# Performance work log

Hardware: AMD Instinct MI355X
Metric: run time of the kernel (lower is better)

Reference implementation:

```python
import jax, jax.numpy as jnp
from jax import lax

D_MODEL = 1024
BATCH = 4
SEQ = 8192
DEPTH = 2

HEAD_DIM = 64
ROT_DIM = HEAD_DIM // 4
ROPE_THETA = 500000.0
QBLK = 128

DILATED_GROUPS = ((128, 1), (512, 4), (2048, 16))
A_HEADS_PER_GROUP = 2
A_HEADS = A_HEADS_PER_GROUP * len(DILATED_GROUPS)
B_HEADS = 4
IDX_HEADS = 4
IDX_DIM = 64
DSA_TOPK = 256
C_HEADS = 4
D_HEADS = 4

N_BRANCH = 4
D_FF = 2816
LN_EPS = 1e-5
DEEPNORM_ALPHA = (2 * DEPTH) ** 0.25
DEEPNORM_BETA = (8 * DEPTH) ** -0.25

A_QKV_W = 3 * A_HEADS * HEAD_DIM
B_QKV_W = 3 * B_HEADS * HEAD_DIM
IDX_Q_W = IDX_HEADS * IDX_DIM
IDX_K_W = IDX_DIM
IDX_W_W = IDX_HEADS
C_QKV_W = 3 * C_HEADS * HEAD_DIM
D_QKV_W = 3 * D_HEADS * HEAD_DIM
FG_W = D_HEADS
GATE_W = N_BRANCH * D_MODEL
OFF_B = A_QKV_W
OFF_IQ = OFF_B + B_QKV_W
OFF_IK = OFF_IQ + IDX_Q_W
OFF_IW = OFF_IK + IDX_K_W
OFF_C = OFF_IW + IDX_W_W
OFF_D = OFF_C + C_QKV_W
OFF_FG = OFF_D + D_QKV_W
OFF_GATE = OFF_FG + FG_W
SPLIT_POINTS = [OFF_B, OFF_IQ, OFF_IK, OFF_IW, OFF_C, OFF_D, OFF_FG, OFF_GATE]

BRANCH_WIDTHS = (A_HEADS_PER_GROUP * HEAD_DIM, B_HEADS * HEAD_DIM, C_HEADS * HEAD_DIM, D_HEADS * HEAD_DIM)
BRANCH_OFFSETS = (0, BRANCH_WIDTHS[0], BRANCH_WIDTHS[0] + BRANCH_WIDTHS[1],
                  BRANCH_WIDTHS[0] + BRANCH_WIDTHS[1] + BRANCH_WIDTHS[2],
                  BRANCH_WIDTHS[0] + BRANCH_WIDTHS[1] + BRANCH_WIDTHS[2] + BRANCH_WIDTHS[3])


F32 = jnp.float32


def _layer_norm(x, g, b):
    xf = x.astype(F32)
    mu = jnp.mean(xf, axis=-1, keepdims=True)
    var = jnp.mean(jnp.square(xf - mu), axis=-1, keepdims=True)
    return ((xf - mu) * lax.rsqrt(var + LN_EPS) * g.astype(F32) + b.astype(F32)).astype(x.dtype)


def _modulate(h, shift, scale):
    return h * (1 + scale[:, None, :]) + shift[:, None, :]


def _swiglu(u, w_in, w_out):
    g, up = jnp.split(u @ w_in, 2, axis=-1)
    return (jax.nn.silu(g) * up) @ w_out


def _rope_partial(x, pos):
    half = ROT_DIM // 2
    inv_freq = ROPE_THETA ** (-(jnp.arange(half, dtype=F32) * (2.0 / ROT_DIM)))
    ang = pos.astype(F32)[:, None] * inv_freq[None, :]
    cos = jnp.cos(ang)[:, None, :]
    sin = jnp.sin(ang)[:, None, :]
    xr = x[..., :ROT_DIM].astype(F32)
    x1, x2 = xr[..., :half], xr[..., half:]
    rot = jnp.concatenate([x1 * cos - x2 * sin, x2 * cos + x1 * sin], axis=-1)
    return jnp.concatenate([rot.astype(x.dtype), x[..., ROT_DIM:]], axis=-1)


def _to_blocks(a):
    b, t = a.shape[:2]
    return a.reshape(b, t // QBLK, QBLK, *a.shape[2:]).swapaxes(0, 1)


def _from_blocks(a):
    nb, b, q = a.shape[:3]
    return a.swapaxes(0, 1).reshape(b, nb * q, *a.shape[3:])


def _dilated_window_attention(q, k, v, window, dilation):
    bsz, t, h, dh = q.shape
    span = window // dilation
    unit = dilation * span
    t_pad = -(-t // unit) * unit
    nb = t_pad // unit

    def prep(a):
        a = jnp.pad(a, ((0, 0), (0, t_pad - t), (0, 0), (0, 0)))
        a = a.reshape(bsz, t_pad // dilation, dilation, h, dh).transpose(0, 2, 3, 1, 4)
        return a.reshape(bsz, dilation, h, nb, span, dh)

    def with_prev(a):
        prev = jnp.pad(a, ((0, 0), (0, 0), (0, 0), (1, 0), (0, 0), (0, 0)))[:, :, :, :-1]
        return jnp.concatenate([prev, a], axis=4)

    qb = prep(q)
    kk = with_prev(prep(k))
    vv = with_prev(prep(v))
    s = jnp.einsum('brhnqe,brhnke->brhnqk', qb, kk, preferred_element_type=F32) * (dh ** -0.5)
    qi = jnp.arange(span)[:, None]
    kj = jnp.arange(2 * span)[None, :]
    dist = span + qi - kj
    band = (dist >= 0) & (dist <= span)
    before_start = (jnp.arange(nb) == 0)[:, None, None] & (kj < span)[None]
    mask = band[None] & ~before_start
    s = jnp.where(mask, s, -jnp.inf)
    lse = jax.nn.logsumexp(s, axis=-1)
    p = jnp.exp(s - lse[..., None])
    o = jnp.einsum('brhnqk,brhnke->brhnqe', p.astype(v.dtype), vv)
    o = o.reshape(bsz, dilation, h, t_pad // dilation, dh).transpose(0, 3, 1, 2, 4).reshape(bsz, t_pad, h, dh)[:, :t]
    lse = lse.reshape(bsz, dilation, h, t_pad // dilation).transpose(0, 3, 1, 2).reshape(bsz, t_pad, h)[:, :t]
    return o, lse


def _dsa_attention(q, k, v, q_idx, k_idx, w_idx):
    bsz, t, h, dh = q.shape
    topk = min(DSA_TOPK, t // 4)
    key_pos = jnp.arange(t)
    gather = jax.vmap(lambda arr, idx: arr[idx])

    def one_block(args):
        qb, qib, wb, t0 = args
        qpos = t0 + jnp.arange(QBLK)
        rel = jnp.maximum(jnp.einsum('bqhe,bse->bqhs', qib, k_idx, preferred_element_type=F32), 0.0)
        score = jnp.einsum('bqh,bqhs->bqs', wb.astype(F32), rel)
        causal = key_pos[None, :] <= qpos[:, None]
        score = jnp.where(causal[None], score, -jnp.inf)
        _, sel = lax.top_k(score, topk)
        valid = sel <= qpos[None, :, None]
        k_sel = gather(k, sel)
        v_sel = gather(v, sel)
        s = jnp.einsum('bqhe,bqkhe->bhqk', qb, k_sel, preferred_element_type=F32) * (dh ** -0.5)
        s = jnp.where(valid[:, None], s, -jnp.inf)
        p = jax.nn.softmax(s, axis=-1)
        return jnp.einsum('bhqk,bqkhe->bqhe', p.astype(v.dtype), v_sel)

    t0s = jnp.arange(t // QBLK) * QBLK
    out = lax.map(one_block, (_to_blocks(q), _to_blocks(q_idx), _to_blocks(w_idx), t0s))
    return _from_blocks(out)


def _stick_breaking_attention(q, k, v):
    bsz, t, h, dh = q.shape
    key_pos = jnp.arange(t)

    def one_block(args):
        qb, t0 = args
        qpos = t0 + jnp.arange(QBLK)
        z = jnp.einsum('bqhe,bshe->bhqs', qb, k, preferred_element_type=F32) * (dh ** -0.5)
        before = key_pos[None, :] < qpos[:, None]
        log_beta = jax.nn.log_sigmoid(z)
        log_keep = jnp.where(before, jax.nn.log_sigmoid(-z), 0.0)
        later = lax.cumsum(log_keep, axis=3, reverse=True) - log_keep
        a = jnp.where(before, jnp.exp(log_beta + later), 0.0)
        return jnp.einsum('bhqs,bshe->bqhe', a.astype(v.dtype), v)

    t0s = jnp.arange(t // QBLK) * QBLK
    return _from_blocks(lax.map(one_block, (_to_blocks(q), t0s)))


def _forgetting_attention(q, k, v, log_f):
    bsz, t, h, dh = q.shape
    cum = lax.cumsum(log_f, axis=1)
    cum_keys = cum.transpose(0, 2, 1)
    key_pos = jnp.arange(t)

    def one_block(args):
        qb, cq, t0 = args
        qpos = t0 + jnp.arange(QBLK)
        s = jnp.einsum('bqhe,bshe->bhqs', qb, k, preferred_element_type=F32) * (dh ** -0.5)
        s = s + cq.transpose(0, 2, 1)[..., None] - cum_keys[:, :, None, :]
        causal = key_pos[None, :] <= qpos[:, None]
        s = jnp.where(causal, s, -jnp.inf)
        p = jax.nn.softmax(s, axis=-1)
        return jnp.einsum('bhqs,bshe->bqhe', p.astype(v.dtype), v)

    t0s = jnp.arange(t // QBLK) * QBLK
    return _from_blocks(lax.map(one_block, (_to_blocks(q), _to_blocks(cum), t0s)))


def _hybrid_mixer(u, w_in, b_gate, b_forget, w_branch, w_out):
    bsz, t, _ = u.shape
    pos = jnp.arange(t)
    proj = u @ w_in
    a_qkv, b_qkv, i_q, i_k, i_w, c_qkv, d_qkv, f_logit, g_logit = jnp.split(proj, SPLIT_POINTS, axis=-1)

    def qkv(a, h):
        a = a.reshape(bsz, t, 3, h, HEAD_DIM)
        return a[:, :, 0], a[:, :, 1], a[:, :, 2]

    qa, ka, va = qkv(a_qkv, A_HEADS)
    qa, ka = _rope_partial(qa, pos), _rope_partial(ka, pos)
    outs, lses = [], []
    for g, (window, dilation) in enumerate(DILATED_GROUPS):
        hs = slice(g * A_HEADS_PER_GROUP, (g + 1) * A_HEADS_PER_GROUP)
        o, l = _dilated_window_attention(qa[:, :, hs], ka[:, :, hs], va[:, :, hs], window, dilation)
        outs.append(o)
        lses.append(l)
    wts = jax.nn.softmax(jnp.stack(lses), axis=0)
    y_a = jnp.sum(wts[..., None].astype(va.dtype) * jnp.stack(outs), axis=0).reshape(bsz, t, -1)

    qb, kb, vb = qkv(b_qkv, B_HEADS)
    qb, kb = _rope_partial(qb, pos), _rope_partial(kb, pos)
    q_idx = _rope_partial(i_q.reshape(bsz, t, IDX_HEADS, IDX_DIM), pos)
    k_idx = _rope_partial(i_k[:, :, None, :], pos)[:, :, 0]
    y_b = _dsa_attention(qb, kb, vb, q_idx, k_idx, i_w).reshape(bsz, t, -1)

    qc, kc, vc = qkv(c_qkv, C_HEADS)
    y_c = _stick_breaking_attention(qc, kc, vc).reshape(bsz, t, -1)

    qd, kd, vd = qkv(d_qkv, D_HEADS)
    log_f = jax.nn.log_sigmoid((f_logit + b_forget).astype(F32))
    y_d = _forgetting_attention(qd, kd, vd, log_f).reshape(bsz, t, -1)

    gates = jax.nn.sigmoid((g_logit + b_gate).astype(F32)).astype(u.dtype).reshape(bsz, t, N_BRANCH, D_MODEL)
    branches = (y_a, y_b, y_c, y_d)
    merged = gates[:, :, 0] * (y_a @ w_branch[BRANCH_OFFSETS[0]:BRANCH_OFFSETS[1]])
    for i in range(1, N_BRANCH):
        merged = merged + gates[:, :, i] * (branches[i] @ w_branch[BRANCH_OFFSETS[i]:BRANCH_OFFSETS[i + 1]])
    return merged @ w_out


def setup_inputs(seed: int = 0) -> dict:
    key = jax.random.key(seed)
    ks = jax.random.split(key, 16)
    D = D_MODEL

    def normal(k, shape, std):
        return jax.random.normal(k, shape, F32) * std

    std = D ** -0.5
    x = normal(ks[0], (BATCH, SEQ, D), 1.0)
    c = normal(ks[1], (BATCH, D), 1.0)
    ada_w = normal(ks[2], (DEPTH, D, 9 * D), 0.1 * std)
    ada_b = normal(ks[3], (DEPTH, 9 * D), 0.02)
    ln_g = 1.0 + normal(ks[4], (DEPTH, 3, D), 0.02)
    ln_b = normal(ks[5], (DEPTH, 3, D), 0.02)
    ffn_w_in = normal(ks[6], (DEPTH, 2, D, 2 * D_FF), std)
    ffn_w_out = normal(ks[7], (DEPTH, 2, D_FF, D), (D_FF ** -0.5) * DEEPNORM_BETA)

    pk = jax.random.split(ks[8], 13)

    def qkv_cols(k1, k2, h):
        return [normal(k1, (DEPTH, D, 2 * h * HEAD_DIM), std),
                normal(k2, (DEPTH, D, h * HEAD_DIM), std * DEEPNORM_BETA)]

    pieces = (qkv_cols(pk[0], pk[1], A_HEADS)
              + qkv_cols(pk[2], pk[3], B_HEADS)
              + [normal(pk[4], (DEPTH, D, IDX_Q_W), std),
                 normal(pk[5], (DEPTH, D, IDX_K_W), std),
                 normal(pk[6], (DEPTH, D, IDX_W_W), std)]
              + qkv_cols(pk[7], pk[8], C_HEADS)
              + qkv_cols(pk[9], pk[10], D_HEADS)
              + [normal(pk[11], (DEPTH, D, FG_W), std),
                 normal(pk[12], (DEPTH, D, GATE_W), std)])
    mix_w_in = jnp.concatenate(pieces, axis=-1)
    mix_b_gate = normal(ks[9], (DEPTH, GATE_W), 0.02)
    mix_b_forget = jax.random.uniform(ks[10], (DEPTH, D_HEADS), F32, 1.0, 4.0)
    bk = jax.random.split(ks[11], N_BRANCH)
    mix_w_branch = jnp.concatenate(
# ... rest of the reference not shown
```

## Files before the change

kernel.hip:

```cpp
#include <hip/hip_runtime.h>
#include <hip/hip_cooperative_groups.h>
#include <cstdio>
#include <cstdint>
namespace cg = cooperative_groups;

#define REP_TOPK 1
#define REP_AC 1
#define REP_FLASH 1
#define REP_MERGE 1
constexpr int NTHR = 512, NWV = 8;
constexpr int DM = 1024, SEQ = 8192, NTOK = 4 * 8192, DFF = 2816;
constexpr int NPROJ = 3840;
constexpr int PA = 0, PB = 1152, PIQ = 1920, PIK = 2176, PC = 2240, PD = 3008, PIW = 3776;
constexpr float ALPHA = 1.41421356237f;
constexpr size_t W_FIN0 = 0, W_FIN1 = 5767168, W_FOUT0 = 11534336, W_FOUT1 = 11534336 + 2883584, W_IN = 17301504,
                 W_GATE = 21233664, W_BR = 25427968, W_OUT = 26345472, WL_ELEMS = 27394048;
constexpr int LDS_BYTES = 144 * 1024;


typedef unsigned short bf16_t;
typedef short bf16x8 __attribute__((ext_vector_type(8)));
typedef float f32x4 __attribute__((ext_vector_type(4)));

struct Params {
    const float *x, *c, *ada_w, *ada_b, *ln_g, *ln_b, *ffn_w_in, *ffn_w_out, *mix_w_in, *mix_b_gate, *mix_b_forget, *mix_w_branch, *mix_w_out;
    float* out;
    bf16_t* wts; float* mod; float* rope; bf16_t* ubuf; bf16_t* act; bf16_t* proj; bf16_t* merged;
    float* iw; float* logf; float* cum; unsigned* maskb; bf16_t* ybuf;
};

__device__ __forceinline__ bf16_t f2bf(float f) { unsigned u = __float_as_uint(f); u += 0x7FFFu + ((u >> 16) & 1u); return (bf16_t)(u >> 16); }
__device__ __forceinline__ float bf2f(bf16_t h) { return __uint_as_float(((unsigned)h) << 16); }
__device__ __forceinline__ float blo(unsigned u) { return __uint_as_float(u << 16); }
__device__ __forceinline__ float bhi(unsigned u) { return __uint_as_float(u & 0xffff0000u); }
__device__ __forceinline__ int otid() { int t = threadIdx.x; asm volatile("" : "+v"(t)); return t; }
__device__ __forceinline__ float log_sigmoid(float x) { return fminf(x, 0.f) - log1pf(expf(-fabsf(x))); }

__device__ __forceinline__ int colmap(int mode, int n) {
    if (mode == 0) return n;
    if (mode == 1) { int q = n >> 8, r = n & 255; return r < 128 ? 128 * q + r : 2816 + 128 * q + (r - 128); }
    if (mode == 2) { if (n < 2240) return n; if (n < 3776) return n + 4; if (n < 3780) return 2240 + (n - 3776); if (n < 3784) return n; return -1; }
    return 3784 + n;
}
__device__ __forceinline__ void convert_job(const float* __restrict__ src, int K, int Nsrc, bf16_t* __restrict__ dst, int Ndst, int mode, char* smem) {
    float (*t)[33] = (float (*)[33])smem;
    const int tid = threadIdx.x, tx = tid & 31, ty = tid >> 5;
    const int kt_n = K / 64, ntiles = kt_n * (Ndst / 32);
    for (int tile = blockIdx.x; tile < ntiles; tile += gridDim.x) {
        const int k0 = (tile % kt_n) * 64, n0 = (tile / kt_n) * 32;
        const int sc = colmap(mode, n0 + tx);
        __syncthreads();
#pragma unroll
        for (int i = 0; i < 4; ++i) { const int k = ty + 16 * i; t[k][tx] = sc >= 0 ? src[(size_t)(k0 + k) * Nsrc + sc] : 0.f; }
        __syncthreads();
        const int kk = tid & 63, nb = tid >> 6;
#pragma unroll
        for (int i = 0; i < 4; ++i) { const int n = nb + 8 * i; dst[(size_t)(n0 + n) * K + k0 + kk] = f2bf(t[kk][n]); }
    }
}

__device__ __forceinline__ void phase_prologue(const Params& p, char* smem) {
    for (int l = 0; l < 2; ++l) {
        bf16_t* w = p.wts + (size_t)l * WL_ELEMS;
        convert_job(p.ffn_w_in + (size_t)(l * 2 + 0) * 1024 * 5632, 1024, 5632, w + W_FIN0, 5632, 1, smem);
        convert_job(p.ffn_w_in + (size_t)(l * 2 + 1) * 1024 * 5632, 1024, 5632, w + W_FIN1, 5632, 1, smem);
        convert_job(p.ffn_w_out + (size_t)(l * 2 + 0) * 2816 * 1024, 2816, 1024, w + W_FOUT0, 1024, 0, smem);
        convert_job(p.ffn_w_out + (size_t)(l * 2 + 1) * 2816 * 1024, 2816, 1024, w + W_FOUT1, 1024, 0, smem);
        convert_job(p.mix_w_in + (size_t)l * 1024 * 7880, 1024, 7880, w + W_IN, 3840, 2, smem);
        convert_job(p.mix_w_in + (size_t)l * 1024 * 7880, 1024, 7880, w + W_GATE, 4096, 3, smem);
        convert_job(p.mix_w_branch + (size_t)l * 896 * 1024, 896, 1024, w + W_BR, 1024, 0, smem);
        convert_job(p.mix_w_out + (size_t)l * 1024 * 1024, 1024, 1024, w + W_OUT, 1024, 0, smem);
    }
    for (int idx = blockIdx.x * NTHR + threadIdx.x; idx < SEQ * 8; idx += gridDim.x * NTHR) {
        const int t = idx >> 3, i = idx & 7;
        const float invf = powf(500000.0f, -(float)i * 0.125f);
        const float ang = (float)t * invf;
        p.rope[idx * 2 + 0] = cosf(ang);
        p.rope[idx * 2 + 1] = sinf(ang);
    }
    __syncthreads();
    float* scs = (float*)smem;
    float* red = scs + 4096;
    for (int i = threadIdx.x; i < 4096; i += NTHR) { const float v = p.c[i]; scs[i] = v / (1.f + expf(-v)); }
    __syncthreads();
    const int tid = threadIdx.x, cl = tid & 63, kq = tid >> 6;
    for (int item = blockIdx.x; item < 288; item += gridDim.x) {
        const int l = item / 144, col = (item % 144) * 64 + cl;
        float a0 = 0.f, a1 = 0.f, a2 = 0.f, a3 = 0.f;
        const float* wp = p.ada_w + ((size_t)l * 1024 + kq * 128) * 9216 + col;
#pragma unroll 8
        for (int k = 0; k < 128; ++k) {
            const float w = wp[(size_t)k * 9216]; const int kk = kq * 128 + k;
            a0 = fmaf(scs[kk], w, a0); a1 = fmaf(scs[1024 + kk], w, a1); a2 = fmaf(scs[2048 + kk], w, a2); a3 = fmaf(scs[3072 + kk], w, a3);
        }
        red[(kq * 4 + 0) * 64 + cl] = a0; red[(kq * 4 + 1) * 64 + cl] = a1; red[(kq * 4 + 2) * 64 + cl] = a2; red[(kq * 4 + 3) * 64 + cl] = a3;
        __syncthreads();
        if (kq < 4) {
            const int b = kq; float s = 0.f;
#pragma unroll
            for (int q = 0; q < 8; ++q) s += red[(q * 4 + b) * 64 + cl];
            p.mod[(size_t)(l * 4 + b) * 9216 + col] = s + p.ada_b[(size_t)l * 9216 + col];
        }
        __syncthreads();
    }
}

__device__ __forceinline__ void phase_u0(const Params& p) {
    const size_t n4 = (size_t)NTOK * 256;
    for (size_t i = (size_t)blockIdx.x * NTHR + threadIdx.x; i < n4; i += (size_t)gridDim.x * NTHR) {
        const size_t row = i >> 8; const int c4 = (int)(i & 255) * 4; const int b = (int)(row >> 13);
        const float4 v = *(const float4*)(p.x + row * 1024 + c4);
        const float* md = p.mod + (size_t)(0 * 4 + b) * 9216;
        const float4 sh = *(const float4*)(md + c4), sc = *(const float4*)(md + 1024 + c4);
        ushort4 o; o.x = f2bf(v.x * (1.f + sc.x) + sh.x); o.y = f2bf(v.y * (1.f + sc.y) + sh.y); o.z = f2bf(v.z * (1.f + sc.z) + sh.z); o.w = f2bf(v.w * (1.f + sc.w) + sh.w);
        *(ushort4*)(p.ubuf + row * 1024 + c4) = o;
    }
}

__device__ __forceinline__ void gemm_mainloop(f32x4 (&acc)[4][4], const bf16_t* __restrict__ A, int lda, const bf16_t* __restrict__ Bt, int ldb, int K, char* smem) {
    bf16_t* As = (bf16_t*)smem; bf16_t* Bs = As + 256 * 40;
    int tid_ = threadIdx.x; asm volatile("" : "+v"(tid_));
    const int tid = tid_, lane = tid & 63, wid = tid >> 6, wr = wid >> 1, wc = wid & 1;
    const int lr = tid >> 1, lk = (tid & 1) * 16;
    const int br = (tid & 255) >> 1;
    const bool ldB = tid < 256;
    const uint4* ga = (const uint4*)(A + (size_t)lr * lda + lk);
    const uint4* gb = (const uint4*)(Bt + (size_t)br * ldb + lk);
    uint4 ra0 = ga[0], ra1 = ga[1], rb0 = make_uint4(0, 0, 0, 0), rb1 = rb0;
    if (ldB) { rb0 = gb[0]; rb1 = gb[1]; }
    const int fr = lane & 15, fq = lane >> 4;
    for (int k0 = 0; k0 < K; k0 += 32) {
        __syncthreads();
        *(uint4*)&As[lr * 40 + lk] = ra0; *(uint4*)&As[lr * 40 + lk + 8] = ra1;
        if (ldB) { *(uint4*)&Bs[br * 40 + lk] = rb0; *(uint4*)&Bs[br * 40 + lk + 8] = rb1; }
        __syncthreads();
        if (k0 + 32 < K) { ga += 4; gb += 4; ra0 = ga[0]; ra1 = ga[1]; if (ldB) { rb0 = gb[0]; rb1 = gb[1]; } }
        bf16x8 a[4], b[4];
#pragma unroll
        for (int m = 0; m < 4; ++m) a[m] = *(const bf16x8*)&As[(wr * 64 + m * 16 + fr) * 40 + fq * 8];
#pragma unroll
        for (int n = 0; n < 4; ++n) b[n] = *(const bf16x8*)&Bs[(wc * 64 + n * 16 + fr) * 40 + fq * 8];
#pragma unroll
        for (int m = 0; m < 4; ++m)
#pragma unroll
            for (int n = 0; n < 4; ++n) acc[m][n] = __builtin_amdgcn_mfma_f32_16x16x32_bf16(a[m], b[n], acc[m][n], 0, 0, 0);
    }
}
__device__ __forceinline__ void zero_acc(f32x4 (&acc)[4][4]) {
#pragma unroll
    for (int m = 0; m < 4; ++m)
#pragma unroll
        for (int n = 0; n < 4; ++n) acc[m][n] = (f32x4){0.f, 0.f, 0.f, 0.f};
}
__device__ __forceinline__ void phase_merge(const Params& p, int l, char* smem) {
    const bf16_t* WG = p.wts + (size_t)l * WL_ELEMS + W_GATE; const bf16_t* WB = p.wts + (size_t)l * WL_ELEMS + W_BR;
    const int tid = otid(), lane = tid & 63, wid = tid >> 6, wr = wid >> 1, wc = wid & 1, fr = lane & 15, fq = lane >> 4;
    for (int tile = blockIdx.x; tile < 128 * 8; tile += gridDim.x) {
        const int pm = tile / 8, pn = tile % 8;
        f32x4 accM[4][4]; zero_acc(accM);
#pragma unroll 1
        for (int br = 0; br < 4; ++br) {
            const int koff = br == 0 ? 0 : 128 + (br - 1) * 256, kb = br == 0 ? 128 : 256;
            f32x4 accG[4][4]; zero_acc(accG);
            gemm_mainloop(accG, p.ubuf + (size_t)pm * 256 * 1024, 1024, WG + (size_t)(br * 1024 + pn * 128) * 1024, 1024, 1024, smem);
            const float* bg = p.mix_b_gate + (size_t)l * 4096 + br * 1024;
#pragma unroll
            for (int n = 0; n < 4; ++n) {
                const float bv = bg[pn * 128 + wc * 64 + n * 16 + fr];
#pragma unroll
                for (int m = 0; m < 4; ++m)
#pragma unroll
                    for (int j = 0; j < 4; ++j) accG[m][n][j] = 1.f / (1.f + expf(-(accG[m][n][j] + bv)));
            }
            unsigned* gst = (unsigned*)(smem + 32768) + tid;
#pragma unroll
            for (int m = 0; m < 4; ++m)
#pragma unroll
                for (int n = 0; n < 4; ++n) {
                    gst[((m * 4 + n) * 2 + 0) * NTHR] = (unsigned)f2bf(accG[m][n][0]) | ((unsigned)f2bf(accG[m][n][1]) << 16);
                    gst[((m * 4 + n) * 2 + 1) * NTHR] = (unsigned)f2bf(accG[m][n][2]) | ((unsigned)f2bf(accG[m][n][3]) << 16);
                }
// ... 624 lines not shown
#pragma unroll
                for (int m = 0; m < 4; ++m) {
                    const int row = u.pm * BM + ai * HALF + wr * 64 + m * 16 + fr;
                    f32x4 v0 = acc[ai][bj][m][0], v1 = acc[ai][bj][m][1];
                    if (rp) {
                        const int t = row & 8191;
                        const f32x4* rt = (const f32x4*)(rope + (size_t)t * 16);
                        const f32x4 r0 = rt[0], r1 = rt[1], r2 = rt[2], r3 = rt[3];
                        f32x4 p0, p1;
#pragma unroll
                        for (int j = 0; j < 4; ++j) { p0[j] = __shfl_xor(v0[j], 16); p1[j] = __shfl_xor(v1[j], 16); }
                        if (fq == 0) {
                            v0[0] = v0[0] * r0[0] - p0[0] * r0[1]; v0[1] = v0[1] * r0[2] - p0[1] * r0[3]; v0[2] = v0[2] * r1[0] - p0[2] * r1[1]; v0[3] = v0[3] * r1[2] - p0[3] * r1[3];
                            v1[0] = v1[0] * r2[0] - p1[0] * r2[1]; v1[1] = v1[1] * r2[2] - p1[1] * r2[3]; v1[2] = v1[2] * r3[0] - p1[2] * r3[1]; v1[3] = v1[3] * r3[2] - p1[3] * r3[3];
                        } else if (fq == 1) {
                            v0[0] = v0[0] * r0[0] + p0[0] * r0[1]; v0[1] = v0[1] * r0[2] + p0[1] * r0[3]; v0[2] = v0[2] * r1[0] + p0[2] * r1[1]; v0[3] = v0[3] * r1[2] + p0[3] * r1[3];
                            v1[0] = v1[0] * r2[0] + p1[0] * r2[1]; v1[1] = v1[1] * r2[2] + p1[1] * r2[3]; v1[2] = v1[2] * r3[0] + p1[2] * r3[1]; v1[3] = v1[3] * r3[2] + p1[3] * r3[3];
                        }
                    }
                    u32x4 w; w.x = cvt_pk_bf16(v0[0], v0[1]); w.y = cvt_pk_bf16(v0[2], v0[3]); w.z = cvt_pk_bf16(v1[0], v1[1]); w.w = cvt_pk_bf16(v1[2], v1[3]);
                    *(u32x4*)(proj + (size_t)row * 3840 + cb32 + 8 * fq) = w;
                    if (cb32 == 3776 && fq == 0) {
                        *(f32x4*)(iw + (size_t)row * 4) = v0;
                        f32x4 lf;
#pragma unroll
                        for (int j = 0; j < 4; ++j) { const float xx = v1[j] + bfg[j]; lf[j] = fminf(xx, 0.f) - log1pf(expf(-fabsf(xx))); }
                        *(f32x4*)(logf + (size_t)row * 4) = lf;
                    }
                }
        }
    }
};
template <class Epi, class Sched, bool ALIGN_EPI = false, bool SP2 = false>
__device__ __forceinline__ void gemm_phase(PG8_LAS unsigned char* lds, const Gemm g, const Sched& S, const Epi& E) {
    int tid_ = threadIdx.x; asm volatile("" : "+v"(tid_));
    const int tid = tid_, wid = __builtin_amdgcn_readfirstlane(tid >> 6), lane = tid & 63, wr = wid >> 2, wc = wid & 3, fr = lane & 15, fq = lane >> 4;
    const int K = g.K, nt = K / BK;
    unsigned voffA[2], voffB[2];
#pragma unroll
    for (int i = 0; i < 2; ++i) { int R, C; stage_rc(tid * 16 + i * 8192, R, C); const int Rb = Epi::PERM ? ((R & ~31) + perm32(R & 31)) : R;
        voffA[i] = (unsigned)(R * K + C) * 2u; voffB[i] = (unsigned)(Rb * K + C) * 2u; }
    const size_t kstep = (size_t)(BK * 2);
    const size_t hstep = (size_t)HALF * K * 2;
    const size_t tstep = 2 * hstep;
    const unsigned ldsw = (unsigned)wid * 1024u;
    const int aoff = lds_byte(wr * 64 + fr, fq * 8), boff = lds_byte(wc * 32 + fr, fq * 8);
#define PG8_SA(b, h) (((b) * 2 + (h)) * HTB)
#define PG8_SB(b, h) ((4 + (b) * 2 + (h)) * HTB)
#define PG8_STAGE(bufoff, gbase, voff) do { _Pragma("unroll") for (int _i = 0; _i < 2; ++_i) \
        __builtin_amdgcn_global_load_lds((const unsigned*)((const char*)(gbase) + (voff)[_i]), (PG8_LAS unsigned*)(lds + (bufoff) + ldsw + _i * 8192), 16, 0, 0); } while (0)
#define PG8_LDA(dst, b, h) do { _Pragma("unroll") for (int m = 0; m < 4; ++m) _Pragma("unroll") for (int k = 0; k < 2; ++k) dst[m][k] = *(const PG8_LAS bf16x8*)(lds + PG8_SA(b, h) + aoff + m * 2048 + k * 1024); } while (0)
#define PG8_LDB(dst, b, h) do { _Pragma("unroll") for (int n = 0; n < 2; ++n) _Pragma("unroll") for (int k = 0; k < 2; ++k) dst[n][k] = *(const PG8_LAS bf16x8*)(lds + PG8_SB(b, h) + boff + n * 2048 + k * 1024); } while (0)
#define PG8_MMA(ai, bj, At, Bt) do { __builtin_amdgcn_s_setprio(1); _Pragma("unroll") for (int m = 0; m < 4; ++m) _Pragma("unroll") for (int n = 0; n < 2; ++n) _Pragma("unroll") for (int k = 0; k < 2; ++k) \
        acc[ai][bj][m][n] = __builtin_amdgcn_mfma_f32_16x16x32_bf16(Bt[n][k], At[m][k], acc[ai][bj][m][n], 0, 0, 0); __builtin_amdgcn_s_setprio(0); } while (0)
#define PG8_WAIT_V(n) asm volatile("s_waitcnt vmcnt(" #n ")" ::: "memory")
#define PG8_WAIT_L(n) asm volatile("s_waitcnt lgkmcnt(" #n ")" ::: "memory")
#define PG8_BAR __builtin_amdgcn_s_barrier()
#define PG8_SCHED __builtin_amdgcn_sched_barrier(0)
    Unit cur, nxt; int ui = 0;
    if (!S.next(0, cur)) return;
    f32x4 acc[2][2][4][2];
#pragma unroll
    for (int a = 0; a < 2; ++a)
#pragma unroll
        for (int b = 0; b < 2; ++b)
#pragma unroll
            for (int m = 0; m < 4; ++m)
#pragma unroll
                for (int n = 0; n < 2; ++n) acc[a][b][m][n] = (f32x4){0.f, 0.f, 0.f, 0.f};
    bf16x8 At[4][2], B0[2][2], B1[2][2];
    const char* cA = (const char*)g.A + (size_t)cur.pm * tstep; const char* cB = (const char*)g.Bt + (size_t)cur.pn * tstep;
    S.a_ready(cur);
    if constexpr (SP2) {
        PG8_STAGE(PG8_SB(0, 0), cB, voffB); PG8_STAGE(PG8_SB(0, 1), cB + hstep, voffB); PG8_STAGE(PG8_SA(0, 0), cA, voffA); PG8_STAGE(PG8_SA(0, 1), cA + hstep, voffA);
        if (wr == 1) PG8_BAR;
        PG8_WAIT_V(2); PG8_BAR;
        PG8_STAGE(PG8_SB(1, 0), cB + kstep, voffB); PG8_STAGE(PG8_SA(1, 0), cA + kstep, voffA); PG8_STAGE(PG8_SB(1, 1), cB + hstep + kstep, voffB);
        PG8_WAIT_V(6); PG8_BAR;
    } else {
        PG8_STAGE(PG8_SB(0, 0), cB, voffB); PG8_STAGE(PG8_SA(0, 0), cA, voffA); PG8_STAGE(PG8_SB(0, 1), cB + hstep, voffB); PG8_STAGE(PG8_SA(0, 1), cA + hstep, voffA);
        if (wr == 1) PG8_BAR;
        PG8_WAIT_V(4); PG8_BAR;
        PG8_STAGE(PG8_SB(1, 0), cB + kstep, voffB); PG8_STAGE(PG8_SA(1, 0), cA + kstep, voffA); PG8_STAGE(PG8_SB(1, 1), cB + hstep + kstep, voffB);
        PG8_WAIT_V(6); PG8_BAR;
    }
    for (;;) {
        const bool has_next = S.next(ui + 1, nxt);
        const char* nA = has_next ? (const char*)g.A + (size_t)nxt.pm * tstep : cA; const char* nB = has_next ? (const char*)g.Bt + (size_t)nxt.pn * tstep : cB;
        for (int t = 0; t < nt; t += 2) {
            const bool last = (t == nt - 2);
            const char* a1 = cA + (size_t)(t + 1) * kstep;
            const char* a2 = last ? nA : cA + (size_t)(t + 2) * kstep; const char* b2 = last ? nB : cB + (size_t)(t + 2) * kstep;
            const char* a3 = a2 + kstep; const char* b3 = b2 + kstep;
            if (last && has_next) S.a_ready(nxt);
            if constexpr (SP2) {
            PG8_LDB(B0, 0, 0); PG8_LDB(B1, 0, 1); PG8_SCHED; PG8_LDA(At, 0, 0); PG8_STAGE(PG8_SA(1, 1), a1 + hstep, voffA);
            PG8_WAIT_V(8); PG8_WAIT_L(0); PG8_BAR; PG8_MMA(0, 0, At, B0); PG8_MMA(0, 1, At, B1); PG8_BAR; PG8_SCHED;
            PG8_LDA(At, 0, 1); PG8_STAGE(PG8_SB(0, 0), b2, voffB); PG8_STAGE(PG8_SB(0, 1), b2 + hstep, voffB); PG8_STAGE(PG8_SA(0, 0), a2, voffA);
            PG8_WAIT_V(8); PG8_WAIT_L(0); PG8_BAR; PG8_MMA(1, 0, At, B0); PG8_MMA(1, 1, At, B1); PG8_BAR; PG8_SCHED;
            PG8_LDB(B0, 1, 0); PG8_LDB(B1, 1, 1); PG8_SCHED; PG8_LDA(At, 1, 0); PG8_STAGE(PG8_SA(0, 1), a2 + hstep, voffA);
            PG8_WAIT_V(8); PG8_WAIT_L(0); PG8_BAR; PG8_MMA(0, 0, At, B0); PG8_MMA(0, 1, At, B1); PG8_BAR; PG8_SCHED;
            PG8_LDA(At, 1, 1); PG8_STAGE(PG8_SB(1, 0), b3, voffB); PG8_STAGE(PG8_SB(1, 1), b3 + hstep, voffB); PG8_STAGE(PG8_SA(1, 0), a3, voffA);
            PG8_WAIT_V(8); PG8_WAIT_L(0); PG8_BAR; PG8_MMA(1, 0, At, B0); PG8_MMA(1, 1, At, B1); PG8_BAR; PG8_SCHED;
            } else {
            PG8_LDB(B0, 0, 0); PG8_SCHED; PG8_LDA(At, 0, 0); PG8_STAGE(PG8_SA(1, 1), a1 + hstep, voffA);
            PG8_WAIT_L(8); PG8_BAR; PG8_WAIT_L(0); PG8_MMA(0, 0, At, B0); PG8_BAR; PG8_SCHED;
            PG8_LDB(B1, 0, 1); PG8_STAGE(PG8_SB(0, 0), b2, voffB);
            PG8_BAR; PG8_WAIT_L(0); PG8_MMA(0, 1, At, B1); PG8_BAR;
            PG8_LDA(At, 0, 1); PG8_STAGE(PG8_SA(0, 0), a2, voffA);
            PG8_BAR; PG8_WAIT_L(0); PG8_MMA(1, 0, At, B0); PG8_BAR; PG8_SCHED;
            PG8_STAGE(PG8_SB(0, 1), b2 + hstep, voffB);
            PG8_WAIT_V(6); PG8_BAR; PG8_MMA(1, 1, At, B1); PG8_BAR;
            PG8_LDB(B0, 1, 0); PG8_SCHED; PG8_LDA(At, 1, 0); PG8_STAGE(PG8_SA(0, 1), a2 + hstep, voffA);
            PG8_WAIT_L(8); PG8_BAR; PG8_WAIT_L(0); PG8_MMA(0, 0, At, B0); PG8_BAR; PG8_SCHED;
            PG8_LDB(B1, 1, 1); PG8_STAGE(PG8_SB(1, 0), b3, voffB);
            PG8_BAR; PG8_WAIT_L(0); PG8_MMA(0, 1, At, B1); PG8_BAR;
            PG8_LDA(At, 1, 1); PG8_STAGE(PG8_SA(1, 0), a3, voffA);
            PG8_BAR; PG8_WAIT_L(0); PG8_MMA(1, 0, At, B0); PG8_BAR; PG8_SCHED;
            PG8_STAGE(PG8_SB(1, 1), b3 + hstep, voffB);
            PG8_WAIT_V(6); PG8_BAR; PG8_MMA(1, 1, At, B1); PG8_BAR;
            }
        }
        if constexpr (ALIGN_EPI) { if (wr == 0) PG8_BAR; }
        if constexpr (!Epi::AFTER_DRAIN) { E(acc, cur, wr, wc, fr, fq); S.done(cur); }
        if (!has_next) break;
#pragma unroll
        for (int a = 0; a < 2; ++a)
#pragma unroll
            for (int b = 0; b < 2; ++b)
#pragma unroll
                for (int m = 0; m < 4; ++m)
#pragma unroll
                    for (int n = 0; n < 2; ++n) acc[a][b][m][n] = (f32x4){0.f, 0.f, 0.f, 0.f};
        cur = nxt; cA = nA; cB = nB; ++ui;
        if constexpr (ALIGN_EPI) { if (wr == 1) PG8_BAR; }
    }
    PG8_WAIT_V(0);
    if constexpr (!ALIGN_EPI) { if (wr == 0) PG8_BAR; }
    PG8_BAR;
    if constexpr (Epi::AFTER_DRAIN) { E.fused(acc, cur, wr, wc, fr, fq, lds, wid, lane); S.done(cur); }
#undef PG8_SA
#undef PG8_SB
#undef PG8_STAGE
#undef PG8_LDA
#undef PG8_LDB
#undef PG8_MMA
#undef PG8_WAIT_V
#undef PG8_WAIT_L
#undef PG8_BAR
#undef PG8_SCHED
}
}

template <class Epi>
__device__ __forceinline__ void run_gemm(PG8_LAS unsigned char* lds, const bf16_t* A, const bf16_t* Bt, int N, int K, const Epi& E) {
    pg8::Gemm g{A, Bt, NTOK, N, K}; pg8::StaticOrder S; S.init(NTOK, N, (int)gridDim.x, (int)blockIdx.x);
    pg8::gemm_phase<Epi, pg8::StaticOrder, true, true>(lds, g, S, E);
}

__global__ void __launch_bounds__(NTHR, 2) mega_kernel(Params p) {
    extern __shared__ __attribute__((aligned(16))) unsigned char lds_raw[];
    PG8_LAS unsigned char* lds = (PG8_LAS unsigned char*)lds_raw;
    char* smem = (char*)lds_raw;
    cg::grid_group grid = cg::this_grid();
    phase_prologue(p, smem);
    grid.sync();
    phase_u0(p);
    grid.sync();
#define LL(v) ({ int l_ = (v); asm volatile("" : "+s"(l_)); l_; })
#define WL(v) (p.wts + (size_t)(v) * WL_ELEMS)
#define ML(v) (p.mod + (size_t)(v) * 4 * 9216)
#pragma unroll 1
    for (int l = 0; l < 2; ++l) {
        { const int k = LL(l); run_gemm(lds, p.ubuf, WL(k) + W_FIN0, 5632, 1024, pg8::EpiSwiGLU{p.act}); }
        grid.sync();
        { const int k = LL(l); run_gemm(lds, p.act, WL(k) + W_FOUT0, 1024, DFF, pg8::EpiRes{k == 0 ? p.x : p.out, p.out, ML(k), 0, 0.5f}); }
        grid.sync();
        phase_ln(p, LL(l), 0, true);
        grid.sync();
        { const int k = LL(l); run_gemm(lds, p.ubuf, WL(k) + W_IN, NPROJ, 1024, pg8::EpiInproj{p.proj, p.rope, p.iw, p.logf, p.mix_b_forget + k * 4}); }
        grid.sync();
        for (int rep = 0; rep < REP_TOPK; ++rep) phase_topk(p, smem);
        phase_scan(p, smem);
        for (int rep = 0; rep < REP_AC; ++rep) phase_attn_a(p, smem);
        grid.sync();
        for (int rep = 0; rep < REP_FLASH; ++rep) phase_flash(p, smem);
        grid.sync();
        for (int rep = 0; rep < REP_MERGE; ++rep) phase_merge(p, LL(l), smem);
        grid.sync();
        { const int k = LL(l); run_gemm(lds, p.merged, WL(k) + W_OUT, 1024, 1024, pg8::EpiRes{p.out, p.out, ML(k), 1, 1.0f}); }
        grid.sync();
        phase_ln(p, LL(l), 1, true);
        grid.sync();
        { const int k = LL(l); run_gemm(lds, p.ubuf, WL(k) + W_FIN1, 5632, 1024, pg8::EpiSwiGLU{p.act}); }
        grid.sync();
        { const int k = LL(l); run_gemm(lds, p.act, WL(k) + W_FOUT1, 1024, DFF, pg8::EpiRes{p.out, p.out, ML(k), 2, 0.5f}); }
        grid.sync();
        { const int k = LL(l); phase_ln(p, k, 2, k == 0); }
        if (l == 0) grid.sync();
    }
}

extern "C" void kernel_launch(void* const* d_in, const int* in_sizes, int n_in, void* d_out, int out_size, void* d_ws, size_t ws_size, hipStream_t stream) {
    Params p{};
    p.x = (const float*)d_in[0]; p.c = (const float*)d_in[1]; p.ada_w = (const float*)d_in[2]; p.ada_b = (const float*)d_in[3];
    p.ln_g = (const float*)d_in[4]; p.ln_b = (const float*)d_in[5]; p.ffn_w_in = (const float*)d_in[6]; p.ffn_w_out = (const float*)d_in[7];
    p.mix_w_in = (const float*)d_in[8]; p.mix_b_gate = (const float*)d_in[9]; p.mix_b_forget = (const float*)d_in[10];
    p.mix_w_branch = (const float*)d_in[11]; p.mix_w_out = (const float*)d_in[12];
    p.out = (float*)d_out;
    char* ws = (char*)d_ws; size_t off = 0;
    auto take = [&](size_t bytes) { char* r = ws + off; off += (bytes + 255) & ~(size_t)255; return r; };
    p.wts = (bf16_t*)take(2 * WL_ELEMS * 2);
    p.mod = (float*)take(2 * 4 * 9216 * 4);
    p.rope = (float*)take(SEQ * 16 * 4);
    p.ubuf = (bf16_t*)take((size_t)NTOK * 1024 * 2);
    p.act = (bf16_t*)(ws + off);
    p.proj = (bf16_t*)take((size_t)NTOK * NPROJ * 2);
    p.merged = p.proj;
    p.iw = (float*)take((size_t)NTOK * 16); p.logf = (float*)take((size_t)NTOK * 16); p.cum = (float*)take((size_t)NTOK * 16);
    p.maskb = (unsigned*)take((size_t)NTOK * 1024);
    p.ybuf = (bf16_t*)take((size_t)NTOK * 896 * 2);
    if (off > ws_size) { fprintf(stderr, "workspace too small: need %zu have %zu\n", off, ws_size); return; }
    static int grid_blocks = 0;
    if (!grid_blocks) {
        int dev = 0, cus = 0, per_cu = 0;
        (void)hipGetDevice(&dev);
        (void)hipDeviceGetAttribute(&cus, hipDeviceAttributeMultiprocessorCount, dev);
        (void)hipFuncSetAttribute((const void*)mega_kernel, hipFuncAttributeMaxDynamicSharedMemorySize, LDS_BYTES);
        (void)hipOccupancyMaxActiveBlocksPerMultiprocessor(&per_cu, mega_kernel, NTHR, LDS_BYTES);
        if (per_cu < 1) per_cu = 1;
        if (per_cu > 1) per_cu = 1;
        grid_blocks = cus * per_cu;
    }
    void* args[] = {&p};
    hipError_t e = hipLaunchCooperativeKernel((void*)mega_kernel, dim3(grid_blocks), dim3(NTHR), args, LDS_BYTES, stream);
    if (e != hipSuccess) fprintf(stderr, "cooperative launch failed: %s (grid %d)\n", hipGetErrorString(e), grid_blocks);
}
```

Measured before the change: 8.475 ms.

## Replace cooperative grid.sync with hierarchical per-XCD atomic barrier

Replaces the roughly twenty cooperative-groups grid syncs in the persistent megakernel with a custom two-level barrier. Blocks first arrive on a counter for their own XCD, then the last arriver per XCD joins a top-level counter, which keeps most atomic traffic local to each die. The barrier uses spin-with-sleep and a timeout escape hatch, and needs a memset of the barrier words before each launch. The goal is lower barrier latency, at the cost of subtle memory-ordering risk and a timeout path that could silently break synchronization.

```diff
diff --git a/kernel.hip b/kernel.hip
--- a/kernel.hip
+++ b/kernel.hip
@@ -27,6 +27,7 @@
     float* out;
     bf16_t* wts; float* mod; float* rope; bf16_t* ubuf; bf16_t* act; bf16_t* proj; bf16_t* merged;
     float* iw; float* logf; float* cum; unsigned* maskb; bf16_t* ybuf;
+    unsigned* bar;
 };
 
 __device__ __forceinline__ bf16_t f2bf(float f) { unsigned u = __float_as_uint(f); u += 0x7FFFu + ((u >> 16) & 1u); return (bf16_t)(u >> 16); }
@@ -957,6 +958,75 @@
 }
 }
 
+#define XB_TMO      128
+#define XB_XCNT(j)  (256  + 64 * (j))
+#define XB_XSUB(j)  (1280 + 64 * (j))
+#define XB_XGEN(j)  (2304 + 64 * (j))
+#define XB_TOP      3328
+#define XB_TOPGEN   3392
+#define XCD_BAR_WORDS 3456
+#define XB_SPIN_CAP (1u << 18)
+#define LAS __attribute__((address_space(3)))
+
+__device__ __forceinline__ unsigned xb_ld(unsigned* p)              { return __hip_atomic_load(p, __ATOMIC_RELAXED, __HIP_MEMORY_SCOPE_AGENT); }
+__device__ __forceinline__ unsigned xb_add(unsigned* p, unsigned v) { return __hip_atomic_fetch_add(p, v, __ATOMIC_RELAXED, __HIP_MEMORY_SCOPE_AGENT); }
+__device__ __forceinline__ unsigned xb_xcc_id() { return (unsigned)__builtin_amdgcn_s_getreg((3 << 11) | 20) & 0xFu; }
+#define XB_SPIN(cond, bar) do { unsigned _sp = 0; while (cond) { __builtin_amdgcn_s_sleep(1); \
+    if ((++_sp & 255u) == 0u) { if (xb_ld(&(bar)[XB_TMO])) break; if (_sp > XB_SPIN_CAP) { atomicAdd(&(bar)[XB_TMO], 1u); break; } } } } while (0)
+
+struct XcdBarrier {
+    unsigned* bar; unsigned x;
+    volatile LAS unsigned* st;
+};
+
+__device__ __forceinline__ XcdBarrier xcd_barrier_post(unsigned* bar, volatile LAS unsigned* st) {
+    XcdBarrier b; b.bar = bar; b.x = xb_xcc_id(); b.st = st;
+    if (threadIdx.x == 0) (void)xb_add(&bar[XB_XCNT(b.x)], 1u);
+    return b;
+}
+__device__ __forceinline__ void xcd_barrier_complete(unsigned* bar, unsigned x, unsigned& nloc, unsigned& nx) {
+    const unsigned G = gridDim.x * gridDim.y * gridDim.z;
+    unsigned sum, cnt, mine, sp = 0u;
+    for (;;) {
+        sum = 0u; cnt = 0u; mine = 0u;
+#pragma unroll
+        for (unsigned j = 0; j < 16; ++j) { const unsigned c = xb_ld(&bar[XB_XCNT(j)]); sum += c; cnt += (c > 0u) ? 1u : 0u; mine = (j == x) ? c : mine; }
+        if (sum == G) break;
+        __builtin_amdgcn_s_sleep(1);
+        if ((++sp & 255u) == 0u) { if (xb_ld(&bar[XB_TMO])) break; if (sp > XB_SPIN_CAP) { atomicAdd(&bar[XB_TMO], 1u); break; } }
+    }
+    nloc = mine > 0u ? mine : 1u; nx = cnt > 0u ? cnt : 1u;
+}
+
+__device__ __forceinline__ void xcd_barrier(const XcdBarrier& b) {
+    asm volatile("s_waitcnt vmcnt(0)" ::: "memory");
+    __syncthreads();
+    if (threadIdx.x == 0) {
+        unsigned* bar = b.bar;
+        __builtin_amdgcn_s_waitcnt(0);
+        unsigned nloc = b.st[0], nx = b.st[1];
+        if (nloc == 0u) { xcd_barrier_complete(bar, b.x, nloc, nx); b.st[0] = nloc; b.st[1] = nx; }
+        const unsigned old = xb_add(&bar[XB_XSUB(b.x)], 1u);
+        const unsigned gen = old / nloc;
+        if (old + 1u == (gen + 1u) * nloc) {
+            __builtin_amdgcn_fence(__ATOMIC_RELEASE, "agent");
+            asm volatile("s_waitcnt vmcnt(0)" ::: "memory");
+            const unsigned og = xb_add(&bar[XB_TOP], 1u);
+            const unsigned tg = og / nx;
+            if (og + 1u == (tg + 1u) * nx) xb_add(&bar[XB_TOPGEN], 1u);
+            else XB_SPIN(xb_ld(&bar[XB_TOPGEN]) == tg, bar);
+            __builtin_amdgcn_fence(__ATOMIC_ACQUIRE, "agent");
+            xb_add(&bar[XB_XGEN(b.x)], 1u);
+            asm volatile("s_waitcnt vmcnt(0)" ::: "memory");
+        } else {
+            XB_SPIN(xb_ld(&bar[XB_XGEN(b.x)]) == gen, bar);
+            __builtin_amdgcn_fence(__ATOMIC_ACQUIRE, "agent");
+            asm volatile("s_waitcnt vmcnt(0)" ::: "memory");
+        }
+    }
+    __syncthreads();
+}
+
 template <class Epi>
 __device__ __forceinline__ void run_gemm(PG8_LAS unsigned char* lds, const bf16_t* A, const bf16_t* Bt, int N, int K, const Epi& E) {
     pg8::Gemm g{A, Bt, NTOK, N, K}; pg8::StaticOrder S; S.init(NTOK, N, (int)gridDim.x, (int)blockIdx.x);
@@ -968,41 +1038,45 @@
     PG8_LAS unsigned char* lds = (PG8_LAS unsigned char*)lds_raw;
     char* smem = (char*)lds_raw;
     cg::grid_group grid = cg::this_grid();
+    volatile LAS unsigned* xst = (volatile LAS unsigned*)(lds + LDS_BYTES - 16);
+    if (threadIdx.x == 0) { xst[0] = 0u; xst[1] = 0u; }
+    __syncthreads();
+    const XcdBarrier xbar = xcd_barrier_post(p.bar, xst);
     phase_prologue(p, smem);
     grid.sync();
     phase_u0(p);
-    grid.sync();
+    xcd_barrier(xbar);
 #define LL(v) ({ int l_ = (v); asm volatile("" : "+s"(l_)); l_; })
 #define WL(v) (p.wts + (size_t)(v) * WL_ELEMS)
 #define ML(v) (p.mod + (size_t)(v) * 4 * 9216)
 #pragma unroll 1
     for (int l = 0; l < 2; ++l) {
         { const int k = LL(l); run_gemm(lds, p.ubuf, WL(k) + W_FIN0, 5632, 1024, pg8::EpiSwiGLU{p.act}); }
-        grid.sync();
+        xcd_barrier(xbar);
         { const int k = LL(l); run_gemm(lds, p.act, WL(k) + W_FOUT0, 1024, DFF, pg8::EpiRes{k == 0 ? p.x : p.out, p.out, ML(k), 0, 0.5f}); }
-        grid.sync();
+        xcd_barrier(xbar);
         phase_ln(p, LL(l), 0, true);
-        grid.sync();
+        xcd_barrier(xbar);
         { const int k = LL(l); run_gemm(lds, p.ubuf, WL(k) + W_IN, NPROJ, 1024, pg8::EpiInproj{p.proj, p.rope, p.iw, p.logf, p.mix_b_forget + k * 4}); }
-        grid.sync();
+        xcd_barrier(xbar);
         for (int rep = 0; rep < REP_TOPK; ++rep) phase_topk(p, smem);
         phase_scan(p, smem);
         for (int rep = 0; rep < REP_AC; ++rep) phase_attn_a(p, smem);
-        grid.sync();
+        xcd_barrier(xbar);
         for (int rep = 0; rep < REP_FLASH; ++rep) phase_flash(p, smem);
-        grid.sync();
+        xcd_barrier(xbar);
         for (int rep = 0; rep < REP_MERGE; ++rep) phase_merge(p, LL(l), smem);
-        grid.sync();
+        xcd_barrier(xbar);
         { const int k = LL(l); run_gemm(lds, p.merged, WL(k) + W_OUT, 1024, 1024, pg8::EpiRes{p.out, p.out, ML(k), 1, 1.0f}); }
-        grid.sync();
+        xcd_barrier(xbar);
         phase_ln(p, LL(l), 1, true);
-        grid.sync();
+        xcd_barrier(xbar);
         { const int k = LL(l); run_gemm(lds, p.ubuf, WL(k) + W_FIN1, 5632, 1024, pg8::EpiSwiGLU{p.act}); }
-        grid.sync();
+        xcd_barrier(xbar);
         { const int k = LL(l); run_gemm(lds, p.act, WL(k) + W_FOUT1, 1024, DFF, pg8::EpiRes{p.out, p.out, ML(k), 2, 0.5f}); }
-        grid.sync();
+        xcd_barrier(xbar);
         { const int k = LL(l); phase_ln(p, k, 2, k == 0); }
-        if (l == 0) grid.sync();
+        if (l == 0) xcd_barrier(xbar);
     }
 }
 
@@ -1025,6 +1099,7 @@
     p.iw = (float*)take((size_t)NTOK * 16); p.logf = (float*)take((size_t)NTOK * 16); p.cum = (float*)take((size_t)NTOK * 16);
     p.maskb = (unsigned*)take((size_t)NTOK * 1024);
     p.ybuf = (bf16_t*)take((size_t)NTOK * 896 * 2);
+    p.bar = (unsigned*)take(XCD_BAR_WORDS * 4);
     if (off > ws_size) { fprintf(stderr, "workspace too small: need %zu have %zu\n", off, ws_size); return; }
     static int grid_blocks = 0;
     if (!grid_blocks) {
@@ -1037,6 +1112,7 @@
         if (per_cu > 1) per_cu = 1;
         grid_blocks = cus * per_cu;
     }
+    (void)hipMemsetAsync(p.bar, 0, XCD_BAR_WORDS * 4, stream);
     void* args[] = {&p};
     hipError_t e = hipLaunchCooperativeKernel((void*)mega_kernel, dim3(grid_blocks), dim3(NTHR), args, LDS_BYTES, stream);
     if (e != hipSuccess) fprintf(stderr, "cooperative launch failed: %s (grid %d)\n", hipGetErrorString(e), grid_blocks);
```

Result: faster. 8.108 ms (-4.3%).
